# Optimization experiments

Measured on AMD Instinct MI355X. Metric: run time of the kernel, lower is better.

## Reference

```python
"""Hybrid chunk-causal streaming-encoder trunk (YOCO-style dual path).

Layers 0..N_A_LAYERS-1: pre-RMSNorm S5 diagonal state-space mixer (64 groups of 16
channels, each driving a 64-dim complex-diagonal MIMO state, ZOH discretised,
associative scan over positions, Re(C s) + D u, GELU, GLU), then a SwiGLU FFN.
After the last S5 layer (including its FFN) one shared K/V is computed: RMSNorm,
then a single projection to [K1 | K2 | V] with partial rotary on K1/K2.
Layers N_A_LAYERS..DEPTH-1: pre-RMSNorm differential attention (own queries Q1/Q2,
learned lambda, per-head RMSNorm, (1 - lambda_init) scale, output projection)
reading the shared K/V under the block-causal chunk mask, then a SwiGLU FFN.
Final RMSNorm.

Input  x: (BATCH, SEQ, D_MODEL) float32.  Output: (BATCH, SEQ, D_MODEL).
"""
import math
import jax, jax.numpy as jnp
from jax import lax

D_MODEL = 1024
BATCH = 1
SEQ = 16384
DEPTH = 2

CHUNK = 64
N_A_LAYERS = DEPTH // 2
N_B_LAYERS = DEPTH - N_A_LAYERS
SSM_GROUP = 16
N_GROUPS = D_MODEL // SSM_GROUP
SSM_STATE = 64
DT_MIN = 1e-3
DT_MAX = 1e-1
N_HEADS = 8
HEAD_DIM = 64
V_DIM = 2 * HEAD_DIM
ROT_DIM = HEAD_DIM // 4
ROPE_THETA = 500000.0
Q_BLOCK = 128
LAMBDA_INIT_STD = 0.1
FFN_HIDDEN = ((8 * D_MODEL + 3 * 256 - 1) // (3 * 256)) * 256
EPS = 1e-6


def rmsnorm(x, g):
    xf = x.astype(jnp.float32)
    xf = xf * lax.rsqrt(jnp.mean(xf * xf, axis=-1, keepdims=True) + EPS)
    return (xf * g.astype(jnp.float32)).astype(x.dtype)


def apply_partial_rope(x, pos):
    half = ROT_DIM // 2
    inv_freq = ROPE_THETA ** (-jnp.arange(half, dtype=jnp.float32) * 2.0 / ROT_DIM)
    ang = pos.astype(jnp.float32)[:, None] * inv_freq[None, :]
    cos = jnp.cos(ang)[None, :, None, :]
    sin = jnp.sin(ang)[None, :, None, :]
    xf = x.astype(jnp.float32)
    x1 = xf[..., :half]
    x2 = xf[..., half:ROT_DIM]
    rest = xf[..., ROT_DIM:]
    return jnp.concatenate([x1 * cos - x2 * sin, x2 * cos + x1 * sin, rest], axis=-1)


def swiglu(hn, w1, w3, w2):
    return (jax.nn.silu(hn @ w1) * (hn @ w3)) @ w2


def _cdiag_combine(e1, e2):
    a1r, a1i, b1r, b1i = e1
    a2r, a2i, b2r, b2i = e2
    return (a2r * a1r - a2i * a1i,
            a2r * a1i + a2i * a1r,
            a2r * b1r - a2i * b1i + b2r,
            a2r * b1i + a2i * b1r + b2i)


def s5_mixer(u, lam_re, lam_im, log_dt, b_re, b_im, c_re, c_im, d_skip, w_glu):
    f32 = jnp.float32
    bsz, L, _ = u.shape
    uf = u.astype(f32)
    lr, li = lam_re.astype(f32), lam_im.astype(f32)
    dt = jnp.exp(log_dt.astype(f32))[:, None]
    mag = jnp.exp(lr * dt)
    abar_re, abar_im = mag * jnp.cos(li * dt), mag * jnp.sin(li * dt)
    nr, ni = abar_re - 1.0, abar_im
    den = lr * lr + li * li
    fr = (nr * lr + ni * li) / den
    fi = (ni * lr - nr * li) / den
    br, bi = b_re.astype(f32), b_im.astype(f32)
    bb_re = fr[..., None] * br - fi[..., None] * bi
    bb_im = fr[..., None] * bi + fi[..., None] * br
    ug = uf.reshape(bsz, L, N_GROUPS, SSM_GROUP)
    bu_re = jnp.einsum('blgc,gpc->blgp', ug, bb_re)
    bu_im = jnp.einsum('blgc,gpc->blgp', ug, bb_im)
    a_re = jnp.broadcast_to(abar_re, bu_re.shape)
    a_im = jnp.broadcast_to(abar_im, bu_im.shape)
    _, _, s_re, s_im = lax.associative_scan(_cdiag_combine, (a_re, a_im, bu_re, bu_im), axis=1)
    y = (jnp.einsum('blgp,gcp->blgc', s_re, c_re.astype(f32))
         - jnp.einsum('blgp,gcp->blgc', s_im, c_im.astype(f32)))
    y = y.reshape(bsz, L, D_MODEL) + d_skip.astype(f32) * uf
    z = jax.nn.gelu(y)
    za, zb = jnp.split(z @ w_glu.astype(f32), 2, axis=-1)
    return (za * jax.nn.sigmoid(zb)).astype(u.dtype)


def shared_kv(h, kv_norm_g, w_kv, pos):
    bsz, L, _ = h.shape
    kv = rmsnorm(h, kv_norm_g) @ w_kv
    hk = N_HEADS * HEAD_DIM
    k1 = kv[..., :hk].reshape(bsz, L, N_HEADS, HEAD_DIM)
    k2 = kv[..., hk:2 * hk].reshape(bsz, L, N_HEADS, HEAD_DIM)
    v = kv[..., 2 * hk:].reshape(bsz, L, N_HEADS, V_DIM).astype(jnp.float32)
    return apply_partial_rope(k1, pos), apply_partial_rope(k2, pos), v


def diff_attention(hn, k1, k2, v, w_q, lq1, lk1, lq2, lk2, subln_g, w_o, lam_init, pos):
    f32 = jnp.float32
    bsz, L, _ = hn.shape
    hq = N_HEADS * HEAD_DIM
    q = hn @ w_q
    q1 = apply_partial_rope(q[..., :hq].reshape(bsz, L, N_HEADS, HEAD_DIM), pos)
    q2 = apply_partial_rope(q[..., hq:].reshape(bsz, L, N_HEADS, HEAD_DIM), pos)
    lam = (jnp.exp(jnp.sum(lq1.astype(f32) * lk1.astype(f32)))
           - jnp.exp(jnp.sum(lq2.astype(f32) * lk2.astype(f32))) + lam_init)
    nblk = L // Q_BLOCK
    q1b = q1.reshape(bsz, nblk, Q_BLOCK, N_HEADS, HEAD_DIM).transpose(1, 0, 2, 3, 4)
    q2b = q2.reshape(bsz, nblk, Q_BLOCK, N_HEADS, HEAD_DIM).transpose(1, 0, 2, 3, 4)
    qpos = pos.reshape(nblk, Q_BLOCK)
    k_chunk = pos // CHUNK
    scale = HEAD_DIM ** -0.5

    def block(args):
        q1c, q2c, qp = args
        mask = (k_chunk[None, :] <= (qp // CHUNK)[:, None])[None, None]
        s1 = jnp.einsum('bqhd,bkhd->bhqk', q1c, k1) * scale
        s2 = jnp.einsum('bqhd,bkhd->bhqk', q2c, k2) * scale
        p1 = jax.nn.softmax(jnp.where(mask, s1, -jnp.inf), axis=-1)
        p2 = jax.nn.softmax(jnp.where(mask, s2, -jnp.inf), axis=-1)
        return jnp.einsum('bhqk,bkhe->bqhe', p1 - lam * p2, v)

    o = lax.map(block, (q1b, q2b, qpos))
    o = o.transpose(1, 0, 2, 3, 4).reshape(bsz, L, N_HEADS, V_DIM)
    o = rmsnorm(o, subln_g) * (1.0 - lam_init)
    return o.reshape(bsz, L, N_HEADS * V_DIM).astype(hn.dtype) @ w_o


def setup_inputs(seed: int = 0) -> dict:
    key = jax.random.key(seed)
    ks = jax.random.split(key, 32)
    f32 = jnp.float32
    D, F, G, P, C = D_MODEL, FFN_HIDDEN, N_GROUPS, SSM_STATE, SSM_GROUP
    nrm = lambda k, shape, s: jax.random.normal(k, shape, f32) * s
    x = jax.random.normal(ks[0], (BATCH, SEQ, D), f32)
    norm_mix_g = 1.0 + nrm(ks[1], (DEPTH, D), 0.02)
    norm_ffn_g = 1.0 + nrm(ks[2], (DEPTH, D), 0.02)
    ffn_w1 = nrm(ks[3], (DEPTH, D, F), D ** -0.5)
    ffn_w3 = nrm(ks[4], (DEPTH, D, F), D ** -0.5)
    ffn_w2 = nrm(ks[5], (DEPTH, F, D), F ** -0.5)
    ssm_lam_re = -0.5 + nrm(ks[6], (N_A_LAYERS, G, P), 0.01)
    ssm_lam_im = math.pi * jnp.arange(P, dtype=f32)[None, None, :] + nrm(ks[7], (N_A_LAYERS, G, P), 0.01)
    ssm_log_dt = jax.random.uniform(ks[8], (N_A_LAYERS, G), f32, math.log(DT_MIN), math.log(DT_MAX))
    ssm_b_re = nrm(ks[9], (N_A_LAYERS, G, P, C), (0.5 / C) ** 0.5)
    ssm_b_im = nrm(ks[10], (N_A_LAYERS, G, P, C), (0.5 / C) ** 0.5)
    ssm_c_re = nrm(ks[11], (N_A_LAYERS, G, C, P), (0.5 / P) ** 0.5)
    ssm_c_im = nrm(ks[12], (N_A_LAYERS, G, C, P), (0.5 / P) ** 0.5)
    ssm_d = nrm(ks[13], (N_A_LAYERS, D), 1.0)
    ssm_w_glu = nrm(ks[14], (N_A_LAYERS, D, 2 * D), D ** -0.5)
    kv_norm_g = 1.0 + nrm(ks[15], (D,), 0.02)
    w_kv = nrm(ks[16], (D, 2 * N_HEADS * HEAD_DIM + N_HEADS * V_DIM), D ** -0.5)
    attn_w_q = nrm(ks[17], (N_B_LAYERS, D, 2 * N_HEADS * HEAD_DIM), D ** -0.5)
    attn_lq1 = nrm(ks[18], (N_B_LAYERS, HEAD_DIM), LAMBDA_INIT_STD)
    attn_lk1 = nrm(ks[19], (N_B_LAYERS, HEAD_DIM), LAMBDA_INIT_STD)
    attn_lq2 = nrm(ks[20], (N_B_LAYERS, HEAD_DIM), LAMBDA_INIT_STD)
    attn_lk2 = nrm(ks[21], (N_B_LAYERS, HEAD_DIM), LAMBDA_INIT_STD)
    attn_subln_g = 1.0 + nrm(ks[22], (N_B_LAYERS, V_DIM), 0.02)
    attn_w_o = nrm(ks[23], (N_B_LAYERS, N_HEADS * V_DIM, D), (N_HEADS * V_DIM) ** -0.5)
    final_norm_g = 1.0 + nrm(ks[24], (D,), 0.02)
    return {"x": x, "norm_mix_g": norm_mix_g, "norm_ffn_g": norm_ffn_g,
            "ffn_w1": ffn_w1, "ffn_w3": ffn_w3, "ffn_w2": ffn_w2,
            "ssm_lam_re": ssm_lam_re, "ssm_lam_im": ssm_lam_im, "ssm_log_dt": ssm_log_dt,
            "ssm_b_re": ssm_b_re, "ssm_b_im": ssm_b_im, "ssm_c_re": ssm_c_re, "ssm_c_im": ssm_c_im,
            "ssm_d": ssm_d, "ssm_w_glu": ssm_w_glu, "kv_norm_g": kv_norm_g, "w_kv": w_kv,
            "attn_w_q": attn_w_q, "attn_lq1": attn_lq1, "attn_lk1": attn_lk1,
            "attn_lq2": attn_lq2, "attn_lk2": attn_lk2, "attn_subln_g": attn_subln_g,
            "attn_w_o": attn_w_o, "final_norm_g": final_norm_g}


def reference(x, norm_mix_g, norm_ffn_g, ffn_w1, ffn_w3, ffn_w2,
              ssm_lam_re, ssm_lam_im, ssm_log_dt, ssm_b_re, ssm_b_im, ssm_c_re, ssm_c_im,
              ssm_d, ssm_w_glu, kv_norm_g, w_kv,
              attn_w_q, attn_lq1, attn_lk1, attn_lq2, attn_lk2, attn_subln_g, attn_w_o,
              final_norm_g):
    L = x.shape[1]
    pos = jnp.arange(L, dtype=jnp.int32)
    h = x
    k1 = k2 = v = None
    for l in range(DEPTH):
        hn = rmsnorm(h, norm_mix_g[l])
        if l < N_A_LAYERS:
            h = h + s5_mixer(hn, ssm_lam_re[l], ssm_lam_im[l], ssm_log_dt[l],
                             ssm_b_re[l], ssm_b_im[l], ssm_c_re[l], ssm_c_im[l],
                             ssm_d[l], ssm_w_glu[l])
        else:
            if l == N_A_LAYERS:
                k1, k2, v = shared_kv(h, kv_norm_g, w_kv, pos)
            j = l - N_A_LAYERS
            lam_init = 0.8 - 0.6 * math.exp(-0.3 * l)
            h = h + diff_attention(hn, k1, k2, v, attn_w_q[j], attn_lq1[j], attn_lk1[j],
                                   attn_lq2[j], attn_lk2[j], attn_subln_g[j], attn_w_o[j],
                                   lam_init, pos)
        h = h + swiglu(rmsnorm(h, norm_ffn_g[l]), ffn_w1[l], ffn_w3[l], ffn_w2[l])
    return rmsnorm(h, final_norm_g)
```

## Files before the change

### kernel.hip

```cpp
#include <hip/hip_runtime.h>
#include <hip/hip_cooperative_groups.h>
#include <stdint.h>
#include <string.h>
#include <stdio.h>
namespace cg = cooperative_groups;

typedef unsigned short bf16_t;
typedef short bf16x8 __attribute__((ext_vector_type(8)));
typedef float f32x16 __attribute__((ext_vector_type(16)));
typedef float f32x4 __attribute__((ext_vector_type(4)));
typedef float f32x2 __attribute__((ext_vector_type(2)));
typedef unsigned u32x4 __attribute__((ext_vector_type(4)));
typedef unsigned u32x2 __attribute__((ext_vector_type(2)));

#define L_SEQ 16384
#define DM 1024
#define FFN 2816
#define NTHREADS 512
#ifndef REP_ATTN
#define REP_ATTN 1
#endif
#ifndef REP_UP
#define REP_UP 1
#endif
#define REP_GLU 1
#define REP_KVQ 1
#define REP_S5 1
#define REP_SLOC 1
#define REP_PREP 1
#define LDS_BYTES 131072
#define EPSV 1e-6f
#define LAM_INIT 0.35550906759096927f
#define QSCALE 0.18033688011112042f

static constexpr size_t MiB = 1024ull * 1024ull;
static constexpr size_t OFF_WGLU = 0;
static constexpr size_t OFF_WUP0 = 4 * MiB;
static constexpr size_t OFF_WDN0 = 15 * MiB;
static constexpr size_t OFF_WKVQ = 20 * MiB + MiB / 2;
static constexpr size_t OFF_WO = 26 * MiB + MiB / 2;
static constexpr size_t OFF_WUP1 = 28 * MiB + MiB / 2;
static constexpr size_t OFF_WDN1 = 39 * MiB + MiB / 2;
static constexpr size_t OFF_SSQ = 45 * MiB;
static constexpr size_t OFF_A64 = 49 * MiB;
static constexpr size_t OFF_BAR = 49 * MiB + MiB / 2;
static constexpr size_t OFF_A = 50 * MiB;
static constexpr size_t OFF_HN0 = OFF_A;
static constexpr size_t OFF_Z = OFF_A + 32 * MiB;
static constexpr size_t OFF_ACT = OFF_A;
static constexpr size_t OFF_K1 = OFF_A;
static constexpr size_t OFF_K2 = OFF_A + 16 * MiB;
static constexpr size_t OFF_VT = OFF_A + 32 * MiB;
static constexpr size_t OFF_Q1 = OFF_A + 64 * MiB;
static constexpr size_t OFF_Q2 = OFF_A + 80 * MiB;
static constexpr size_t OFF_B = 146 * MiB;
static constexpr size_t OFF_KT = OFF_B;
static constexpr size_t OFF_W1 = OFF_B + 4 * MiB;
static constexpr size_t OFF_W3 = OFF_B + 20 * MiB;
static constexpr size_t OFF_SLOC = OFF_B + 36 * MiB;
static constexpr size_t OFF_SPREV = OFF_B + 44 * MiB;
static constexpr size_t OFF_HB = OFF_B;
static constexpr size_t OFF_ON = OFF_B + 32 * MiB;

struct WJob { const float* src; bf16_t* dst; const float* gain; int K; int N; int ldsrc; int col0; int mode; int rowoff; float scale; int tile0; int ntn; int pad; };

struct Params {
    const float *x, *norm_mix_g, *norm_ffn_g, *ffn_w1, *ffn_w3, *ffn_w2;
    const float *lam_re, *lam_im, *log_dt, *b_re, *b_im, *c_re, *c_im, *ssm_d, *w_glu;
    const float *kv_norm_g, *w_kv, *w_q, *lq1, *lk1, *lq2, *lk2, *subln_g, *w_o, *final_g;
    float* out;
    char* ws;
    WJob jobs[12];
    int njobs; int ntiles_w;
};

__device__ __forceinline__ int get_tid(int wave_s) { int t = wave_s * 64 + (int)__builtin_amdgcn_mbcnt_hi(~0u, __builtin_amdgcn_mbcnt_lo(~0u, 0u)); asm volatile("" : "+v"(t)); return t; }
__device__ __forceinline__ unsigned pk_bf16(float lo, float hi) { unsigned r; asm("v_cvt_pk_bf16_f32 %0, %1, %2" : "=v"(r) : "v"(lo), "v"(hi)); return r; }
__device__ __forceinline__ float bf_lo(unsigned u) { return __uint_as_float(u << 16); }
__device__ __forceinline__ float bf_hi(unsigned u) { return __uint_as_float(u & 0xffff0000u); }
__device__ __forceinline__ float fast_rcp(float x) { return __builtin_amdgcn_rcpf(x); }
__device__ __forceinline__ float fast_exp2(float x) { return __builtin_amdgcn_exp2f(x); }
__device__ __forceinline__ float sigmoidf_(float x) { return fast_rcp(1.0f + fast_exp2(-1.4426950408889634f * x)); }
__device__ __forceinline__ float gelu_tanh(float x) {
// ... 55 lines not shown
#pragma unroll
        for (int mb = 0; mb < 2; ++mb) b1[mb] = *(const bf16x8*)(st + boff + mb * 2048 + ch1);
#pragma unroll
        for (int nb = 0; nb < 4; ++nb)
#pragma unroll
            for (int mb = 0; mb < 2; ++mb) acc[nb][mb] = __builtin_amdgcn_mfma_f32_32x32x16_bf16(a0[nb], b0[mb], acc[nb][mb], 0, 0, 0);
        const int rem = nk - 1 - t;
        if (rem >= 3) asm volatile("s_waitcnt vmcnt(8)" ::: "memory");
        else if (rem == 2) asm volatile("s_waitcnt vmcnt(4)" ::: "memory");
        else asm volatile("s_waitcnt vmcnt(0)" ::: "memory");
        asm volatile("s_waitcnt lgkmcnt(0)" ::: "memory");
        __builtin_amdgcn_s_barrier(); asm volatile("" ::: "memory");
        if (t + 4 < nk) issue(t + 4);
        if (t + 1 < nk) {
            const char* sn = lds + ((t + 1) & 3) * 32768;
#pragma unroll
            for (int nb = 0; nb < 4; ++nb) a0[nb] = *(const bf16x8*)(sn + aoff + nb * 2048 + ch0);
#pragma unroll
            for (int mb = 0; mb < 2; ++mb) b0[mb] = *(const bf16x8*)(sn + boff + mb * 2048 + ch0);
        }
#pragma unroll
        for (int nb = 0; nb < 4; ++nb)
#pragma unroll
            for (int mb = 0; mb < 2; ++mb) acc[nb][mb] = __builtin_amdgcn_mfma_f32_32x32x16_bf16(a1[nb], b1[mb], acc[nb][mb], 0, 0, 0);
    }
    TileCtx c; c.wn = wn; c.wm = wm; c.lane = lane;
    epi(acc, c);
}

template <int NPART>
__device__ __forceinline__ float rstd_from(const float* ssq, int token) {
    float v[NPART];
#pragma unroll
    for (int i = 0; i < NPART; ++i) v[i] = ssq[(size_t)i * L_SEQ + token];
    float s = 0.f;
#pragma unroll
    for (int i = 0; i < NPART; ++i) s += v[i];
    return rsqrtf(s * (1.0f / DM) + EPSV);
}

struct EpiSloc {
    float* dst;
    __device__ __forceinline__ void pre(int, int, int) {}
    __device__ __forceinline__ void operator()(f32x16 (&acc)[4][2], const TileCtx& c) const {
        if (c.wn != 0) return;
        const int lr = c.lane & 31, h = c.lane >> 5;
#pragma unroll
        for (int mb = 0; mb < 2; ++mb) { const int m = c.wm * 64 + mb * 32 + lr;
#pragma unroll
            for (int nb = 0; nb < 4; ++nb)
#pragma unroll
                for (int rq = 0; rq < 4; ++rq) { const int n = nb * 32 + rq * 8 + 4 * h;
                    f32x4 v = {acc[nb][mb][4 * rq], acc[nb][mb][4 * rq + 1], acc[nb][mb][4 * rq + 2], acc[nb][mb][4 * rq + 3]};
                    *(f32x4*)(dst + (size_t)m * 128 + n) = v; } }
    }
};

struct EpiS5 {
    const bf16_t* hn0; const float* dskip; bf16_t* z; int g; int n0;
    __device__ __forceinline__ void pre(int, int, int) {}
    __device__ __forceinline__ void operator()(f32x16 (&acc)[4][2], const TileCtx& c) const {
        const int lr = c.lane & 31, h = c.lane >> 5;
#pragma unroll
        for (int mb = 0; mb < 2; ++mb) { const int j = c.wm * 64 + mb * 32 + lr;
            u32x2 uu[16];
#pragma unroll
            for (int q = 0; q < 16; ++q) { const int n = n0 + c.wn * 128 + (q >> 2) * 32 + (q & 3) * 8 + 4 * h; uu[q] = *(const u32x2*)(hn0 + (size_t)(j * 64 + (n >> 4)) * DM + g * 16 + (n & 15)); }
            asm volatile("" ::: "memory");
#pragma unroll
            for (int q = 0; q < 16; ++q) { const int nb = q >> 2, rq = q & 3; const int n = n0 + c.wn * 128 + nb * 32 + rq * 8 + 4 * h; const int t = n >> 4, cc = n & 15;
                const size_t off = (size_t)(j * 64 + t) * DM + g * 16 + cc; const f32x4 d4 = *(const f32x4*)(dskip + g * 16 + cc);
                const float y0 = acc[nb][mb][4 * rq] + d4[0] * bf_lo(uu[q][0]), y1 = acc[nb][mb][4 * rq + 1] + d4[1] * bf_hi(uu[q][0]);
                const float y2 = acc[nb][mb][4 * rq + 2] + d4[2] * bf_lo(uu[q][1]), y3 = acc[nb][mb][4 * rq + 3] + d4[3] * bf_hi(uu[q][1]);
                u32x2 o; o[0] = pk_bf16(gelu_tanh(y0), gelu_tanh(y1)); o[1] = pk_bf16(gelu_tanh(y2), gelu_tanh(y3));
                *(u32x2*)(z + off) = o; }
            asm volatile("" ::: "memory"); }
    }
};

struct EpiGlu {
    const float* x; float* out; bf16_t* hb; float* ssq; int n0, m0;
    __device__ __forceinline__ void pre(int, int, int) {}
    __device__ __forceinline__ void operator()(f32x16 (&acc)[4][2], const TileCtx& c) const {
        const int lr = c.lane & 31, h = c.lane >> 5;
#pragma unroll
        for (int mb = 0; mb < 2; ++mb) { const int m = m0 + c.wm * 64 + mb * 32 + lr; float s = 0.f;
            const size_t rowoff = (size_t)m * DM + ((n0 + c.wn * 128) >> 1) + 4 * h;
            f32x4 xv[8];
#pragma unroll
            for (int q = 0; q < 8; ++q) xv[q] = *(const f32x4*)(x + rowoff + (q >> 1) * 16 + (q & 1) * 8);
            asm volatile("" ::: "memory");
#pragma unroll
            for (int q = 0; q < 8; ++q) { const int nb = q >> 1, rg = q & 1; const size_t off = rowoff + nb * 16 + rg * 8; f32x4 o;
#pragma unroll
                for (int e = 0; e < 4; ++e) { o[e] = xv[q][e] + acc[nb][mb][rg * 8 + e] * sigmoidf_(acc[nb][mb][rg * 8 + 4 + e]); s += o[e] * o[e]; }
                *(f32x4*)(out + off) = o; u32x2 b; b[0] = pk_bf16(o[0], o[1]); b[1] = pk_bf16(o[2], o[3]); *(u32x2*)(hb + off) = b; }
            asm volatile("" ::: "memory");
            s += __shfl_xor(s, 32);
            if (h == 0) ssq[(size_t)((n0 >> 8) * 2 + c.wn) * L_SEQ + m] = s; }
    }
};

template <int NPART> struct EpiUp {
    const float* ssq; bf16_t* act; int n0, m0; float rsv[2];
    __device__ __forceinline__ void pre(int wm, int lane, int) {
#pragma unroll
        for (int mb = 0; mb < 2; ++mb) rsv[mb] = rstd_from<NPART>(ssq, m0 + wm * 64 + mb * 32 + (lane & 31)); }
    __device__ __forceinline__ void operator()(f32x16 (&acc)[4][2], const TileCtx& c) const {
        const int lr = c.lane & 31, h = c.lane >> 5;
#pragma unroll
        for (int mb = 0; mb < 2; ++mb) { const int m = m0 + c.wm * 64 + mb * 32 + lr; const float rs = rsv[mb];
#pragma unroll
            for (int nb = 0; nb < 4; ++nb)
#pragma unroll
                for (int rg = 0; rg < 2; ++rg) { const int f = ((n0 + c.wn * 128 + nb * 32) >> 1) + rg * 8 + 4 * h; float o[4];
#pragma unroll
                    for (int e = 0; e < 4; ++e) { const float a = acc[nb][mb][rg * 8 + e] * rs, b = acc[nb][mb][rg * 8 + 4 + e] * rs; o[e] = a * sigmoidf_(a) * b; }
                    u32x2 bb; bb[0] = pk_bf16(o[0], o[1]); bb[1] = pk_bf16(o[2], o[3]); *(u32x2*)(act + (size_t)m * FFN + f) = bb; } }
    }
};

struct EpiRes {
    float* out; bf16_t* hb; float* ssq; int n0, m0;
    __device__ __forceinline__ void pre(int, int, int) {}
// ... 93 lines not shown
        f32x2 f; f[0] = (nr * lr + ni * li) / den; f[1] = (ni * lr - nr * li) / den; zf[tid] = f;
    }
    __syncthreads();
    for (int e = tid; e < 1024; e += NTHREADS) {
        const int pp = e >> 4;
        const float br = p.b_re[(size_t)g * 1024 + e], bi = p.b_im[(size_t)g * 1024 + e];
        const f32x2 f = zf[pp]; f32x2 v; v[0] = f[0] * br - f[1] * bi; v[1] = f[0] * bi + f[1] * br; bb[e] = v;
        f32x2 cv; cv[0] = p.c_re[(size_t)g * 1024 + e]; cv[1] = p.c_im[(size_t)g * 1024 + e]; cc[e] = cv;
    }
    __syncthreads();
    bf16_t* kt = (bf16_t*)(p.ws + OFF_KT) + (size_t)g * 127 * 256;
    bf16_t* w1 = (bf16_t*)(p.ws + OFF_W1) + (size_t)g * 128 * 1024;
    bf16_t* w3 = (bf16_t*)(p.ws + OFF_W3) + (size_t)g * 1024 * 128;
    {
        const int cp = tid & 255, c = cp >> 4, c2 = cp & 15, half = tid >> 8;
        float acc[32];
#pragma unroll
        for (int l = 0; l < 32; ++l) acc[l] = 0.f;
        for (int pp = 0; pp < 64; ++pp) {
            const f32x2 cv = cc[c * 64 + pp], bv = bb[pp * 16 + c2];
            const float cbr = cv[0] * bv[0] - cv[1] * bv[1], cbi = cv[0] * bv[1] + cv[1] * bv[0];
#pragma unroll
            for (int l = 0; l < 32; ++l) { const f32x2 a = apow[(half * 32 + l) * 64 + pp]; acc[l] += cbr * a[0] - cbi * a[1]; }
        }
#pragma unroll
        for (int l = 0; l < 32; ++l) kt[(size_t)(63 + half * 32 + l) * 256 + cp] = (bf16_t)(pk_bf16(acc[l], 0.f) & 0xffffu);
        for (int e = tid; e < 63 * 256 / 8; e += NTHREADS) { u32x4 zz = {0u, 0u, 0u, 0u}; *(u32x4*)(kt + e * 8) = zz; }
    }
    for (int q = tid; q < 128 * 128; q += NTHREADS) {
        const int pq = q >> 7, kc = q & 127, tau = kc >> 1, c0 = (kc & 1) * 8, pp = pq & 63, im = pq >> 6;
        const f32x2 a = apow[(63 - tau) * 64 + pp]; float v[8];
#pragma unroll
        for (int e = 0; e < 8; ++e) { const f32x2 b = bb[pp * 16 + c0 + e]; v[e] = im ? (a[0] * b[1] + a[1] * b[0]) : (a[0] * b[0] - a[1] * b[1]); }
        u32x4 o; o[0] = pk_bf16(v[0], v[1]); o[1] = pk_bf16(v[2], v[3]); o[2] = pk_bf16(v[4], v[5]); o[3] = pk_bf16(v[6], v[7]);
        *(u32x4*)(w1 + (size_t)pq * 1024 + kc * 8) = o;
    }
    for (int q = tid; q < 1024 * 16; q += NTHREADS) {
        const int n = q >> 4, p0 = (q & 15) * 8, t = n >> 4, c = n & 15, im = p0 >> 6; float v[8];
#pragma unroll
        for (int e = 0; e < 8; ++e) { const int pp = (p0 + e) & 63; const f32x2 a = apow[(t + 1) * 64 + pp]; const f32x2 cv = cc[c * 64 + pp];
            v[e] = im ? -(cv[0] * a[1] + cv[1] * a[0]) : (cv[0] * a[0] - cv[1] * a[1]); }
        u32x4 o; o[0] = pk_bf16(v[0], v[1]); o[1] = pk_bf16(v[2], v[3]); o[2] = pk_bf16(v[4], v[5]); o[3] = pk_bf16(v[6], v[7]);
        *(u32x4*)(w3 + (size_t)n * 128 + p0) = o;
    }
    if (tid < 64) ((f32x2*)(p.ws + OFF_A64))[g * 64 + tid] = apow[64 * 64 + tid];
    __syncthreads();
}

__device__ __forceinline__ void wtile(const int wave_s, const Params& p, int t, char* lds) {
    int j = 0;
    for (int i = 1; i < p.njobs; ++i) if (t >= p.jobs[i].tile0) j = i;
    const WJob& J = p.jobs[j];
    const int lt = t - J.tile0, kt = lt / J.ntn, nt = lt - kt * J.ntn;
    const int k0 = kt * 64, nl0 = nt * 64;
    float* T = (float*)lds;
    int tid = get_tid(wave_s); asm volatile("" : "+v"(tid));
#pragma unroll
    for (int i = 0; i < 2; ++i) { const int kk = i * 32 + (tid >> 4), n4 = (tid & 15) * 4;
        f32x4 v = *(const f32x4*)(J.src + (size_t)(k0 + kk) * J.ldsrc + J.col0 + nl0 + n4);
        float sc = J.scale; if (J.gain) sc *= J.gain[k0 + kk];
        T[kk * 65 + n4] = v[0] * sc; T[kk * 65 + n4 + 1] = v[1] * sc; T[kk * 65 + n4 + 2] = v[2] * sc; T[kk * 65 + n4 + 3] = v[3] * sc; }
    __syncthreads();
    { const int nn = tid >> 3, kc = (tid & 7) * 8; float v[8];
#pragma unroll
        for (int e = 0; e < 8; ++e) v[e] = T[(kc + e) * 65 + nn];
        const int n = nl0 + nn; int row = (J.mode == 0) ? n : ((n >> 3) * 16 + (n & 7) + (J.mode == 2 ? 8 : 0)); row += J.rowoff;
        u32x4 o; o[0] = pk_bf16(v[0], v[1]); o[1] = pk_bf16(v[2], v[3]); o[2] = pk_bf16(v[4], v[5]); o[3] = pk_bf16(v[6], v[7]);
        *(u32x4*)(J.dst + (size_t)row * J.K + k0 + kc) = o; }
    __syncthreads();
}

__device__ __forceinline__ void rms0_item(const int wave_s, const Params& p, int item) {
    const int lane = get_tid(wave_s) & 63, wid = wave_s;
    bf16_t* hn0 = (bf16_t*)(p.ws + OFF_HN0);
    for (int r = 0; r < 8; ++r) {
        const int row = item * 64 + wid * 8 + r;
        f32x4 v[4]; float s = 0.f;
#pragma unroll
        for (int i = 0; i < 4; ++i) { v[i] = *(const f32x4*)(p.x + (size_t)row * DM + lane * 4 + 256 * i); s += v[i][0] * v[i][0] + v[i][1] * v[i][1] + v[i][2] * v[i][2] + v[i][3] * v[i][3]; }
#pragma unroll
        for (int o = 32; o >= 1; o >>= 1) s += __shfl_xor(s, o);
        const float rs = rsqrtf(s * (1.0f / DM) + EPSV);
#pragma unroll
        for (int i = 0; i < 4; ++i) { const f32x4 g = *(const f32x4*)(p.norm_mix_g + lane * 4 + 256 * i);
            u32x2 o; o[0] = pk_bf16(v[i][0] * rs * g[0], v[i][1] * rs * g[1]); o[1] = pk_bf16(v[i][2] * rs * g[2], v[i][3] * rs * g[3]);
            *(u32x2*)(hn0 + (size_t)row * DM + lane * 4 + 256 * i) = o; }
    }
}

__device__ __forceinline__ void attn_item(const int wave_s, const Params& p, int head, int qb, float lam, char* lds) {
    int tid = get_tid(wave_s); asm volatile("" : "+v"(tid));
    const int lane = tid & 63, wid = tid >> 6;
    const int mp = wid >> 2, g = wid & 3;
    const int lr = lane & 31, h = lane >> 5, sw = (lane >> 1) & 7;
    const bf16_t* K1 = (const bf16_t*)(p.ws + OFF_K1) + (size_t)head * L_SEQ * 64;
    const bf16_t* K2 = (const bf16_t*)(p.ws + OFF_K2) + (size_t)head * L_SEQ * 64;
    const bf16_t* VT = (const bf16_t*)(p.ws + OFF_VT) + (size_t)head * 128 * L_SEQ;
    const bf16_t* Q = (const bf16_t*)(p.ws + (mp ? OFF_Q2 : OFF_Q1)) + (size_t)head * L_SEQ * 64;
    const int q0 = qb * 128 + g * 32;
    bf16x8 qf[4];
#pragma unroll
    for (int s = 0; s < 4; ++s) qf[s] = *(const bf16x8*)(Q + (size_t)(q0 + lr) * 64 + 16 * s + 8 * h);
    const int nkt = 2 * qb + 2;
    const int my_last = 2 * qb + (g >> 1);
    f32x16 O[4];
#pragma unroll
    for (int e = 0; e < 4; ++e)
#pragma unroll
        for (int r = 0; r < 16; ++r) O[e][r] = 0.f;
    float m_run = -1e30f, l_run = 0.f;
    const int lrow = lane >> 3;
    const int ck = (lane & 7) ^ (((wave_s & 1) * 4 + (lane >> 4)) & 7);
    const int cv0 = (lane & 7) ^ (lane >> 4), cv1 = (lane & 7) ^ (4 + (lane >> 4));
    const bf16_t* k1p = K1 + (size_t)(wave_s * 8 + lrow) * 64 + ck * 8;
    const bf16_t* k2p = K2 + (size_t)(wave_s * 8 + lrow) * 64 + ck * 8;
    const bf16_t* v0p = VT + (size_t)(wave_s * 16 + lrow) * L_SEQ + cv0 * 8;
    const bf16_t* v1p = VT + (size_t)(wave_s * 16 + 8 + lrow) * L_SEQ + cv1 * 8;
    auto issue = [&](int kt) {
        char* st = lds + (kt & 3) * 32768;
        __builtin_amdgcn_global_load_lds((const unsigned*)(k1p + (size_t)kt * 4096), (__attribute__((address_space(3))) unsigned*)(st + wave_s * 1024), 16, 0, 0);
        __builtin_amdgcn_global_load_lds((const unsigned*)(k2p + (size_t)kt * 4096), (__attribute__((address_space(3))) unsigned*)(st + 8192 + wave_s * 1024), 16, 0, 0);
        __builtin_amdgcn_global_load_lds((const unsigned*)(v0p + kt * 64), (__attribute__((address_space(3))) unsigned*)(st + 16384 + wave_s * 2048), 16, 0, 0);
        __builtin_amdgcn_global_load_lds((const unsigned*)(v1p + kt * 64), (__attribute__((address_space(3))) unsigned*)(st + 16384 + wave_s * 2048 + 1024), 16, 0, 0);
    };
    issue(0); issue(1);
    if (nkt > 2) issue(2);
    if (nkt > 2) asm volatile("s_waitcnt vmcnt(8)" ::: "memory");
    else asm volatile("s_waitcnt vmcnt(4)" ::: "memory");
    __builtin_amdgcn_s_barrier(); asm volatile("" ::: "memory");
    const int koff_ = mp * 8192 + lr * 128, voff_ = 16384 + lr * 128;
    int chk[4], chv[4];
#pragma unroll
    for (int s = 0; s < 4; ++s) { chk[s] = ((2 * s + h) ^ sw) << 4; chv[s] = chk[s]; }
    bf16x8 kf[8], vf[8];
#pragma unroll
    for (int i = 0; i < 8; ++i) kf[i] = *(const bf16x8*)(lds + koff_ + (i >> 2) * 4096 + chk[i & 3]);
    for (int kt = 0; kt < nkt; ++kt) {
        const bool active = kt <= my_last;
        const char* stg = lds + (kt & 3) * 32768;
// ... 76 lines not shown
            for (int r = 0; r < 16; ++r) { const float o = O[e][r] * inv - ex[((g * 4 + e) * 16 + r) * 64 + lane]; O[e][r] = o; ss += o * o; }
        ss += __shfl_xor(ss, 32);
        const float rs = rsqrtf(ss * (1.0f / 128.0f) + EPSV) * (1.0f - LAM_INIT);
        bf16_t* on = (bf16_t*)(p.ws + OFF_ON) + (size_t)(q0 + lr) * DM + head * 128;
#pragma unroll
        for (int e = 0; e < 4; ++e)
#pragma unroll
            for (int rq = 0; rq < 4; ++rq) { const int ee = e * 32 + rq * 8 + 4 * h; const f32x4 gg = *(const f32x4*)(p.subln_g + ee);
                u32x2 b; b[0] = pk_bf16(O[e][4 * rq] * rs * gg[0], O[e][4 * rq + 1] * rs * gg[1]); b[1] = pk_bf16(O[e][4 * rq + 2] * rs * gg[2], O[e][4 * rq + 3] * rs * gg[3]);
                *(u32x2*)(on + ee) = b; }
    }
    __syncthreads();
}


__device__ __forceinline__ void gbar(const int wave_s, unsigned* ctr, unsigned target) {
    __syncthreads();
    if (get_tid(wave_s) == 0) {
        __builtin_amdgcn_fence(__ATOMIC_RELEASE, "agent");
        asm volatile("s_waitcnt vmcnt(0)" ::: "memory");
        __hip_atomic_fetch_add(ctr, 1u, __ATOMIC_RELAXED, __HIP_MEMORY_SCOPE_AGENT);
        while (__hip_atomic_load(ctr, __ATOMIC_RELAXED, __HIP_MEMORY_SCOPE_AGENT) < target) __builtin_amdgcn_s_sleep(2);
        __builtin_amdgcn_fence(__ATOMIC_ACQUIRE, "agent");
        asm volatile("s_waitcnt vmcnt(0)" ::: "memory");
    }
    __syncthreads();
}


__device__ __forceinline__ bool tile_map(int r, int bid, int nb, int NT, int& nt, int& mt) {
    if (nb == 256) {
        const int x = bid & 7, li = bid >> 3, q = li + 32 * r;
        if (q >= 8 * NT) return false;
        const int mi = q & 3, rest = q >> 2, mg = rest / NT;
        nt = rest - mg * NT; mt = x * 8 + mg * 4 + mi; return true;
    }
    const int t = bid + r * nb; if (t >= NT * 64) return false;
    nt = t % NT; mt = t / NT; return true;
}

__global__ void __launch_bounds__(NTHREADS) mega(const Params p) {
    __shared__ __attribute__((aligned(16))) char lds[LDS_BYTES];
    cg::grid_group grid = cg::this_grid();
    const int wave_s = __builtin_amdgcn_readfirstlane((int)(threadIdx.x >> 6));
    const int nb = gridDim.x, bid = blockIdx.x;
    char* ws = p.ws;
    bf16_t* hn0 = (bf16_t*)(ws + OFF_HN0);
    bf16_t* hb = (bf16_t*)(ws + OFF_HB);
    float* ssq0 = (float*)(ws + OFF_SSQ);
    float* ssq1 = ssq0 + 16 * L_SEQ; float* ssq2 = ssq1 + 16 * L_SEQ; float* ssq3 = ssq2 + 16 * L_SEQ;
    const Seg nul = {nullptr, 0, 0, nullptr, 0, 0};
    unsigned* bar = (unsigned*)(ws + OFF_BAR); unsigned nbar = 0;

    { const int nitems = 64 + p.ntiles_w + 256;
      for (int rep = 0; rep < REP_PREP; ++rep)
      for (int it = bid; it < nitems; it += nb) {
          if (it < 64) s5_tables(wave_s, p, it, lds);
          else if (it < 64 + p.ntiles_w) wtile(wave_s, p, it - 64, lds);
          else rms0_item(wave_s, p, it - 64 - p.ntiles_w);
      } }
    grid.sync();
    for (int rep = 0; rep < REP_SLOC; ++rep)
    for (int g = bid; g < 64; g += nb) {
        Seg s = {(const bf16_t*)(ws + OFF_W1) + (size_t)g * 128 * 1024, 1024, 16, hn0 + g * 16, 65536, 1024};
        EpiSloc e = {(float*)(ws + OFF_SLOC) + (size_t)g * 256 * 128};
        gemm_tile(wave_s, lds, s, 16, nul, 0, e);
    }
    gbar(wave_s, bar, (unsigned)nb * (++nbar));
    for (int rep = 0; rep < REP_S5; ++rep)
    for (int t0 = bid; t0 < 256; t0 += nb) {
        const int t = (nb == 256) ? ((t0 & 7) * 32 + (t0 >> 3)) : t0;
        const int g = t >> 2, i = 3 - (t & 3);
        bf16_t* sprev = (bf16_t*)(ws + OFF_SPREV) + (size_t)t * 256 * 128;
        {
            const int lane_ = get_tid(wave_s) & 63, w_ = wave_s;
            const f32x2 a = ((const f32x2*)(ws + OFF_A64))[g * 64 + lane_];
            const float* sl = (const float*)(ws + OFF_SLOC) + (size_t)g * 256 * 128 + (size_t)(w_ * 32) * 128;
            float xr[32], xi[32];
#pragma unroll
            for (int j = 0; j < 32; ++j) { xr[j] = sl[j * 128 + lane_]; xi[j] = sl[j * 128 + 64 + lane_]; }
            float sr = 0.f, si = 0.f;
#pragma unroll
            for (int j = 0; j < 32; ++j) { const float nr = a[0] * sr - a[1] * si + xr[j], ni = a[0] * si + a[1] * sr + xi[j]; sr = nr; si = ni; }
            f32x2* carry = (f32x2*)lds;
            { f32x2 c; c[0] = sr; c[1] = si; carry[w_ * 64 + lane_] = c; }
            float pr = a[0], pi = a[1];
#pragma unroll
            for (int q = 0; q < 5; ++q) { const float nr = pr * pr - pi * pi, ni = 2.f * pr * pi; pr = nr; pi = ni; }
            __syncthreads();
#pragma unroll
            for (int j = 0; j < 32; ++j) { xr[j] = __builtin_nontemporal_load(sl + j * 128 + lane_); xi[j] = __builtin_nontemporal_load(sl + j * 128 + 64 + lane_); }
            sr = 0.f; si = 0.f;
            for (int v = 0; v < w_; ++v) { const f32x2 c = carry[v * 64 + lane_]; const float nr = pr * sr - pi * si + c[0], ni = pr * si + pi * sr + c[1]; sr = nr; si = ni; }
            bf16_t* sp = sprev + (size_t)(w_ * 32) * 128;
#pragma unroll
            for (int j = 0; j < 32; ++j) {
                sp[j * 128 + lane_] = (bf16_t)(pk_bf16(sr, 0.f) & 0xffffu); sp[j * 128 + 64 + lane_] = (bf16_t)(pk_bf16(si, 0.f) & 0xffffu);
                const float nr = a[0] * sr - a[1] * si + xr[j], ni = a[0] * si + a[1] * sr + xi[j]; sr = nr; si = ni;
            }
            __threadfence();
        }
        __syncthreads();
        Seg s0 = {(const bf16_t*)(ws + OFF_KT) + (size_t)g * 127 * 256 + 63 * 256 + (size_t)(i * 256) * 16, 16, -256, hn0 + g * 16, 65536, 1024};
        Seg s1 = {(const bf16_t*)(ws + OFF_W3) + (size_t)g * 1024 * 128 + (size_t)(i * 256) * 128, 128, 16, sprev, 128, 16};
        EpiS5 e = {hn0, p.ssm_d, (bf16_t*)(ws + OFF_Z), g, i * 256};
        gemm_tile(wave_s, lds, s0, 4 * (i + 1), s1, 2, e);
    }
    gbar(wave_s, bar, (unsigned)nb * (++nbar));
    for (int rep = 0; rep < REP_GLU; ++rep)
    for (int r = 0, nt, mt; tile_map(r, bid, nb, 8, nt, mt); ++r) {
        Seg s = {(const bf16_t*)(ws + OFF_WGLU) + (size_t)nt * 256 * DM, DM, 16, (const bf16_t*)(ws + OFF_Z) + (size_t)mt * 256 * DM, DM, 16};
        EpiGlu e = {p.x, p.out, hb, ssq0, nt * 256, mt * 256};
        gemm_tile(wave_s, lds, s, 16, nul, 0, e);
    }
    gbar(wave_s, bar, (unsigned)nb * (++nbar));
#pragma unroll
    for (int layer = 0; layer < 2; ++layer) {
        if (layer == 1) {
            for (int rep = 0; rep < REP_KVQ; ++rep)
            for (int r = 0, nt, mt; tile_map(r, bid, nb, 12, nt, mt); ++r) {
                Seg s = {(const bf16_t*)(ws + OFF_WKVQ) + (size_t)nt * 256 * DM, DM, 16, hb + (size_t)mt * 256 * DM, DM, 16};
                EpiKvq e = {ssq1, ws, nt * 256, mt * 256, {0.f, 0.f}};
                gemm_tile(wave_s, lds, s, 16, nul, 0, e);
            }
            gbar(wave_s, bar, (unsigned)nb * (++nbar));
            {
                float a1 = 0.f, a2 = 0.f;
                for (int i = 0; i < 64; ++i) { a1 += p.lq1[i] * p.lk1[i]; a2 += p.lq2[i] * p.lk2[i]; }
                const float lam = expf(a1) - expf(a2) + LAM_INIT;
                for (int rep = 0; rep < REP_ATTN; ++rep)
                for (int it = bid; it < 1024; it += nb) {
                    const int head = it & 7, r = it >> 3, rnd = r >> 5, j = r & 31;
                    const int qb = (rnd == 0) ? 127 - j : (rnd == 1) ? 64 + j : (rnd == 2) ? 63 - j : j;
                    attn_item(wave_s, p, head, qb, lam, lds);
                }
            }
            gbar(wave_s, bar, (unsigned)nb * (++nbar));
            for (int r = 0, nt, mt; tile_map(r, bid, nb, 4, nt, mt); ++r) {
                Seg s = {(const bf16_t*)(ws + OFF_WO) + (size_t)nt * 256 * DM, DM, 16, (const bf16_t*)(ws + OFF_ON) + (size_t)mt * 256 * DM, DM, 16};
                EpiRes e = {p.out, hb, ssq2, nt * 256, mt * 256};
                gemm_tile(wave_s, lds, s, 16, nul, 0, e);
            }
            gbar(wave_s, bar, (unsigned)nb * (++nbar));
        }
        {
            const bf16_t* wup = (const bf16_t*)(ws + (layer ? OFF_WUP1 : OFF_WUP0));
            for (int rep = 0; rep < REP_UP; ++rep)
            for (int r = 0, nt, mt; tile_map(r, bid, nb, 22, nt, mt); ++r) {
                Seg s = {wup + (size_t)nt * 256 * DM, DM, 16, hb + (size_t)mt * 256 * DM, DM, 16};
                if (layer == 0) { EpiUp<16> e = {ssq0, (bf16_t*)(ws + OFF_ACT), nt * 256, mt * 256, {0.f, 0.f}}; gemm_tile(wave_s, lds, s, 16, nul, 0, e); }
                else { EpiUp<8> e = {ssq2, (bf16_t*)(ws + OFF_ACT), nt * 256, mt * 256, {0.f, 0.f}}; gemm_tile(wave_s, lds, s, 16, nul, 0, e); }
            }
        }
        gbar(wave_s, bar, (unsigned)nb * (++nbar));
        {
            const bf16_t* wdn = (const bf16_t*)(ws + (layer ? OFF_WDN1 : OFF_WDN0));
            for (int r = 0, nt, mt; tile_map(r, bid, nb, 4, nt, mt); ++r) {
                Seg s = {wdn + (size_t)nt * 256 * FFN, FFN, 16, (const bf16_t*)(ws + OFF_ACT) + (size_t)mt * 256 * FFN, FFN, 16};
                EpiRes e = {p.out, layer ? (bf16_t*)nullptr : hb, layer ? ssq3 : ssq1, nt * 256, mt * 256};
                gemm_tile(wave_s, lds, s, FFN / 64, nul, 0, e);
            }
        }
        gbar(wave_s, bar, (unsigned)nb * (++nbar));
    }
    {
        const int lane = get_tid(wave_s) & 63, wid = wave_s;
        for (int row = bid * 8 + wid; row < L_SEQ; row += nb * 8) {
            float s = 0.f;
            for (int i = 0; i < 8; ++i) s += ssq3[(size_t)i * L_SEQ + row];
            const float rs = rsqrtf(s * (1.0f / DM) + EPSV);
#pragma unroll
            for (int i = 0; i < 4; ++i) { const size_t off = (size_t)row * DM + lane * 4 + 256 * i;
                f32x4 v = *(const f32x4*)(p.out + off); const f32x4 g = *(const f32x4*)(p.final_g + lane * 4 + 256 * i);
                v[0] *= rs * g[0]; v[1] *= rs * g[1]; v[2] *= rs * g[2]; v[3] *= rs * g[3]; *(f32x4*)(p.out + off) = v; }
        }
    }
}

static void add_job(Params& P, int& nt, const float* src, bf16_t* dst, const float* gain, int K, int N, int ld, int col0, int mode, int rowoff, float scale) {
    WJob& J = P.jobs[P.njobs++];
    J.src = src; J.dst = dst; J.gain = gain; J.K = K; J.N = N; J.ldsrc = ld; J.col0 = col0; J.mode = mode; J.rowoff = rowoff; J.scale = scale; J.tile0 = nt; J.ntn = N / 64; J.pad = 0;
    nt += (K / 64) * (N / 64);
}

extern "C" void kernel_launch(void* const* d_in, const int* in_sizes, int n_in, void* d_out, int out_size, void* d_ws, size_t ws_size, hipStream_t stream) {
    Params P; memset(&P, 0, sizeof(P));
    P.x = (const float*)d_in[0]; P.norm_mix_g = (const float*)d_in[1]; P.norm_ffn_g = (const float*)d_in[2];
    P.ffn_w1 = (const float*)d_in[3]; P.ffn_w3 = (const float*)d_in[4]; P.ffn_w2 = (const float*)d_in[5];
    P.lam_re = (const float*)d_in[6]; P.lam_im = (const float*)d_in[7]; P.log_dt = (const float*)d_in[8];
    P.b_re = (const float*)d_in[9]; P.b_im = (const float*)d_in[10]; P.c_re = (const float*)d_in[11]; P.c_im = (const float*)d_in[12];
    P.ssm_d = (const float*)d_in[13]; P.w_glu = (const float*)d_in[14]; P.kv_norm_g = (const float*)d_in[15]; P.w_kv = (const float*)d_in[16];
    P.w_q = (const float*)d_in[17]; P.lq1 = (const float*)d_in[18]; P.lk1 = (const float*)d_in[19]; P.lq2 = (const float*)d_in[20]; P.lk2 = (const float*)d_in[21];
    P.subln_g = (const float*)d_in[22]; P.w_o = (const float*)d_in[23]; P.final_g = (const float*)d_in[24];
    P.out = (float*)d_out; P.ws = (char*)d_ws;
    char* ws = (char*)d_ws; int nt = 0;
    const size_t FW = (size_t)DM * FFN;
    add_job(P, nt, P.w_glu, (bf16_t*)(ws + OFF_WGLU), nullptr, DM, 1024, 2048, 0, 1, 0, 1.0f);
    add_job(P, nt, P.w_glu, (bf16_t*)(ws + OFF_WGLU), nullptr, DM, 1024, 2048, 1024, 2, 0, 1.0f);
    add_job(P, nt, P.ffn_w1, (bf16_t*)(ws + OFF_WUP0), P.norm_ffn_g, DM, FFN, FFN, 0, 1, 0, 1.0f);
    add_job(P, nt, P.ffn_w3, (bf16_t*)(ws + OFF_WUP0), P.norm_ffn_g, DM, FFN, FFN, 0, 2, 0, 1.0f);
    add_job(P, nt, P.ffn_w2, (bf16_t*)(ws + OFF_WDN0), nullptr, FFN, DM, DM, 0, 0, 0, 1.0f);
    add_job(P, nt, P.w_kv, (bf16_t*)(ws + OFF_WKVQ), P.kv_norm_g, DM, 2048, 2048, 0, 0, 0, 1.0f);
    add_job(P, nt, P.w_q, (bf16_t*)(ws + OFF_WKVQ), P.norm_mix_g + DM, DM, 1024, 1024, 0, 0, 2048, QSCALE);
    add_job(P, nt, P.w_o, (bf16_t*)(ws + OFF_WO), nullptr, DM, DM, DM, 0, 0, 0, 1.0f);
    add_job(P, nt, P.ffn_w1 + FW, (bf16_t*)(ws + OFF_WUP1), P.norm_ffn_g + DM, DM, FFN, FFN, 0, 1, 0, 1.0f);
    add_job(P, nt, P.ffn_w3 + FW, (bf16_t*)(ws + OFF_WUP1), P.norm_ffn_g + DM, DM, FFN, FFN, 0, 2, 0, 1.0f);
    add_job(P, nt, P.ffn_w2 + FW, (bf16_t*)(ws + OFF_WDN1), nullptr, FFN, DM, DM, 0, 0, 0, 1.0f);
    P.ntiles_w = nt;
    static int grid_blocks = 0;
    if (!grid_blocks) {
        int dev = 0, cus = 0, per_cu = 0;
        hipGetDevice(&dev);
        hipDeviceGetAttribute(&cus, hipDeviceAttributeMultiprocessorCount, dev);
        hipOccupancyMaxActiveBlocksPerMultiprocessor(&per_cu, mega, NTHREADS, 0);
        if (per_cu < 1) per_cu = 1;
        grid_blocks = cus * 1;
    }
    hipMemsetAsync(ws + OFF_BAR, 0, 256, stream);
    void* args[] = {&P};
    hipError_t e = hipLaunchCooperativeKernel((void*)mega, dim3(grid_blocks), dim3(NTHREADS), args, 0, stream);
    if (e != hipSuccess) fprintf(stderr, "cooperative launch failed: %s (grid %d)\n", hipGetErrorString(e), grid_blocks);
}
```

Measured before the change: 2.453 ms.

## Group-major hn0 layout, fuse S5 carry scan into local GEMM, widen weight tiles

Stores the normalized input hn0 and the S5 activation z in a group-major layout, so the per-group GEMMs read contiguous 16-wide slices instead of strided rows. The intra-chunk state scan is moved into the local-state GEMM stage and operates on an LDS-resident result, removing the global SLOC round trip and the per-tile rescan in the S5 stage. Weight conversion tiles are widened from 64 to 256 columns, and the prep phase gives the S5 table work a dedicated set of blocks. This raises LDS use and changes the GLU GEMM's A-operand strides, which costs some locality in that stage.

```diff
diff --git a/kernel.hip b/kernel.hip
--- a/kernel.hip
+++ b/kernel.hip
@@ -28,7 +28,7 @@
 #define REP_S5 1
 #define REP_SLOC 1
 #define REP_PREP 1
-#define LDS_BYTES 131072
+#define LDS_BYTES 139264
 #define EPSV 1e-6f
 #define LAM_INIT 0.35550906759096927f
 #define QSCALE 0.18033688011112042f
@@ -190,7 +190,7 @@
 #pragma unroll
                 for (int rq = 0; rq < 4; ++rq) { const int n = nb * 32 + rq * 8 + 4 * h;
                     f32x4 v = {acc[nb][mb][4 * rq], acc[nb][mb][4 * rq + 1], acc[nb][mb][4 * rq + 2], acc[nb][mb][4 * rq + 3]};
-                    *(f32x4*)(dst + (size_t)m * 128 + n) = v; } }
+                    *(f32x4*)(dst + m * 132 + n) = v; } }
     }
 };
 
@@ -203,11 +203,11 @@
         for (int mb = 0; mb < 2; ++mb) { const int j = c.wm * 64 + mb * 32 + lr;
             u32x2 uu[16];
 #pragma unroll
-            for (int q = 0; q < 16; ++q) { const int n = n0 + c.wn * 128 + (q >> 2) * 32 + (q & 3) * 8 + 4 * h; uu[q] = *(const u32x2*)(hn0 + (size_t)(j * 64 + (n >> 4)) * DM + g * 16 + (n & 15)); }
+            for (int q = 0; q < 16; ++q) { const int n = n0 + c.wn * 128 + (q >> 2) * 32 + (q & 3) * 8 + 4 * h; uu[q] = *(const u32x2*)(hn0 + (size_t)g * 262144 + (size_t)j * 1024 + n); }
             asm volatile("" ::: "memory");
 #pragma unroll
             for (int q = 0; q < 16; ++q) { const int nb = q >> 2, rq = q & 3; const int n = n0 + c.wn * 128 + nb * 32 + rq * 8 + 4 * h; const int t = n >> 4, cc = n & 15;
-                const size_t off = (size_t)(j * 64 + t) * DM + g * 16 + cc; const f32x4 d4 = *(const f32x4*)(dskip + g * 16 + cc);
+                const size_t off = (size_t)g * 262144 + (size_t)(j * 64 + t) * 16 + cc; const f32x4 d4 = *(const f32x4*)(dskip + g * 16 + cc);
                 const float y0 = acc[nb][mb][4 * rq] + d4[0] * bf_lo(uu[q][0]), y1 = acc[nb][mb][4 * rq + 1] + d4[1] * bf_hi(uu[q][0]);
                 const float y2 = acc[nb][mb][4 * rq + 2] + d4[2] * bf_lo(uu[q][1]), y3 = acc[nb][mb][4 * rq + 3] + d4[3] * bf_hi(uu[q][1]);
                 u32x2 o; o[0] = pk_bf16(gelu_tanh(y0), gelu_tanh(y1)); o[1] = pk_bf16(gelu_tanh(y2), gelu_tanh(y3));
@@ -407,21 +407,26 @@
     for (int i = 1; i < p.njobs; ++i) if (t >= p.jobs[i].tile0) j = i;
     const WJob& J = p.jobs[j];
     const int lt = t - J.tile0, kt = lt / J.ntn, nt = lt - kt * J.ntn;
-    const int k0 = kt * 64, nl0 = nt * 64;
+    const int k0 = kt * 64, nl0 = nt * 256;
     float* T = (float*)lds;
     int tid = get_tid(wave_s); asm volatile("" : "+v"(tid));
-#pragma unroll
-    for (int i = 0; i < 2; ++i) { const int kk = i * 32 + (tid >> 4), n4 = (tid & 15) * 4;
-        f32x4 v = *(const f32x4*)(J.src + (size_t)(k0 + kk) * J.ldsrc + J.col0 + nl0 + n4);
-        float sc = J.scale; if (J.gain) sc *= J.gain[k0 + kk];
-        T[kk * 65 + n4] = v[0] * sc; T[kk * 65 + n4 + 1] = v[1] * sc; T[kk * 65 + n4 + 2] = v[2] * sc; T[kk * 65 + n4 + 3] = v[3] * sc; }
-    __syncthreads();
-    { const int nn = tid >> 3, kc = (tid & 7) * 8; float v[8];
-#pragma unroll
-        for (int e = 0; e < 8; ++e) v[e] = T[(kc + e) * 65 + nn];
+    const int c4 = (tid & 63) * 4, kb = tid >> 6;
+    f32x4 v[8];
+#pragma unroll
+    for (int i = 0; i < 8; ++i) v[i] = *(const f32x4*)(J.src + (size_t)(k0 + kb + 8 * i) * J.ldsrc + J.col0 + nl0 + c4);
+#pragma unroll
+    for (int i = 0; i < 8; ++i) { const int kk = kb + 8 * i; float sc = J.scale; if (J.gain) sc *= J.gain[k0 + kk];
+        T[kk * 257 + c4] = v[i][0] * sc; T[kk * 257 + c4 + 1] = v[i][1] * sc; T[kk * 257 + c4 + 2] = v[i][2] * sc; T[kk * 257 + c4 + 3] = v[i][3] * sc; }
+    __syncthreads();
+    { const int nn = tid >> 1, kh = (tid & 1) * 32;
         const int n = nl0 + nn; int row = (J.mode == 0) ? n : ((n >> 3) * 16 + (n & 7) + (J.mode == 2 ? 8 : 0)); row += J.rowoff;
-        u32x4 o; o[0] = pk_bf16(v[0], v[1]); o[1] = pk_bf16(v[2], v[3]); o[2] = pk_bf16(v[4], v[5]); o[3] = pk_bf16(v[6], v[7]);
-        *(u32x4*)(J.dst + (size_t)row * J.K + k0 + kc) = o; }
+        bf16_t* d = J.dst + (size_t)row * J.K + k0 + kh;
+#pragma unroll
+        for (int q = 0; q < 4; ++q) { float w[8];
+#pragma unroll
+            for (int e = 0; e < 8; ++e) w[e] = T[(kh + q * 8 + e) * 257 + nn];
+            u32x4 o; o[0] = pk_bf16(w[0], w[1]); o[1] = pk_bf16(w[2], w[3]); o[2] = pk_bf16(w[4], w[5]); o[3] = pk_bf16(w[6], w[7]);
+            *(u32x4*)(d + q * 8) = o; } }
     __syncthreads();
 }
 
@@ -439,7 +444,7 @@
 #pragma unroll
         for (int i = 0; i < 4; ++i) { const f32x4 g = *(const f32x4*)(p.norm_mix_g + lane * 4 + 256 * i);
             u32x2 o; o[0] = pk_bf16(v[i][0] * rs * g[0], v[i][1] * rs * g[1]); o[1] = pk_bf16(v[i][2] * rs * g[2], v[i][3] * rs * g[3]);
-            *(u32x2*)(hn0 + (size_t)row * DM + lane * 4 + 256 * i) = o; }
+            { const int col = lane * 4 + 256 * i; *(u32x2*)(hn0 + (size_t)(col >> 4) * 262144 + (size_t)(row >> 6) * 1024 + (row & 63) * 16 + (col & 15)) = o; } }
     }
 }
 
@@ -622,56 +627,54 @@
     const Seg nul = {nullptr, 0, 0, nullptr, 0, 0};
     unsigned* bar = (unsigned*)(ws + OFF_BAR); unsigned nbar = 0;
 
-    { const int nitems = 64 + p.ntiles_w + 256;
-      for (int rep = 0; rep < REP_PREP; ++rep)
-      for (int it = bid; it < nitems; it += nb) {
-          if (it < 64) s5_tables(wave_s, p, it, lds);
-          else if (it < 64 + p.ntiles_w) wtile(wave_s, p, it - 64, lds);
-          else rms0_item(wave_s, p, it - 64 - p.ntiles_w);
+    { const int nwork = p.ntiles_w + 256;
+      for (int rep = 0; rep < REP_PREP; ++rep) {
+          if (nb >= 128) {
+              if (bid < 64) s5_tables(wave_s, p, bid, lds);
+              else for (int it = bid - 64; it < nwork; it += nb - 64) { if (it < p.ntiles_w) wtile(wave_s, p, it, lds); else rms0_item(wave_s, p, it - p.ntiles_w); }
+          } else {
+              for (int it = bid; it < 64 + nwork; it += nb) { if (it < 64) s5_tables(wave_s, p, it, lds); else if (it < 64 + p.ntiles_w) wtile(wave_s, p, it - 64, lds); else rms0_item(wave_s, p, it - 64 - p.ntiles_w); }
+          }
       } }
     grid.sync();
     for (int rep = 0; rep < REP_SLOC; ++rep)
     for (int g = bid; g < 64; g += nb) {
-        Seg s = {(const bf16_t*)(ws + OFF_W1) + (size_t)g * 128 * 1024, 1024, 16, hn0 + g * 16, 65536, 1024};
-        EpiSloc e = {(float*)(ws + OFF_SLOC) + (size_t)g * 256 * 128};
+        Seg s = {(const bf16_t*)(ws + OFF_W1) + (size_t)g * 128 * 1024, 1024, 16, hn0 + (size_t)g * 262144, 1024, 16};
+        EpiSloc e = {(float*)lds};
         gemm_tile(wave_s, lds, s, 16, nul, 0, e);
+        __syncthreads();
+        {
+            const int lane_ = get_tid(wave_s) & 63, w_ = wave_s;
+            const f32x2 a = ((const f32x2*)(ws + OFF_A64))[g * 64 + lane_];
+            const float* sl = (const float*)lds + (w_ * 32) * 132;
+            float sr = 0.f, si = 0.f;
+#pragma unroll
+            for (int j = 0; j < 32; ++j) { const float xr = sl[j * 132 + lane_], xi = sl[j * 132 + 64 + lane_]; const float nr = a[0] * sr - a[1] * si + xr, ni = a[0] * si + a[1] * sr + xi; sr = nr; si = ni; }
+            f32x2* carry = (f32x2*)(lds + 135168);
+            { f32x2 c; c[0] = sr; c[1] = si; carry[w_ * 64 + lane_] = c; }
+            float pr = a[0], pi = a[1];
+#pragma unroll
+            for (int q = 0; q < 5; ++q) { const float nr = pr * pr - pi * pi, ni = 2.f * pr * pi; pr = nr; pi = ni; }
+            __syncthreads();
+            sr = 0.f; si = 0.f;
+            for (int v = 0; v < w_; ++v) { const f32x2 c = carry[v * 64 + lane_]; const float nr = pr * sr - pi * si + c[0], ni = pr * si + pi * sr + c[1]; sr = nr; si = ni; }
+            bf16_t* sp = (bf16_t*)(ws + OFF_SPREV) + (size_t)g * 256 * 128 + (size_t)(w_ * 32) * 128;
+#pragma unroll
+            for (int j = 0; j < 32; ++j) {
+                sp[j * 128 + lane_] = (bf16_t)(pk_bf16(sr, 0.f) & 0xffffu); sp[j * 128 + 64 + lane_] = (bf16_t)(pk_bf16(si, 0.f) & 0xffffu);
+                const float xr = sl[j * 132 + lane_], xi = sl[j * 132 + 64 + lane_];
+                const float nr = a[0] * sr - a[1] * si + xr, ni = a[0] * si + a[1] * sr + xi; sr = nr; si = ni;
+            }
+        }
+        __syncthreads();
     }
     gbar(wave_s, bar, (unsigned)nb * (++nbar));
     for (int rep = 0; rep < REP_S5; ++rep)
     for (int t0 = bid; t0 < 256; t0 += nb) {
         const int t = (nb == 256) ? ((t0 & 7) * 32 + (t0 >> 3)) : t0;
         const int g = t >> 2, i = 3 - (t & 3);
-        bf16_t* sprev = (bf16_t*)(ws + OFF_SPREV) + (size_t)t * 256 * 128;
-        {
-            const int lane_ = get_tid(wave_s) & 63, w_ = wave_s;
-            const f32x2 a = ((const f32x2*)(ws + OFF_A64))[g * 64 + lane_];
-            const float* sl = (const float*)(ws + OFF_SLOC) + (size_t)g * 256 * 128 + (size_t)(w_ * 32) * 128;
-            float xr[32], xi[32];
-#pragma unroll
-            for (int j = 0; j < 32; ++j) { xr[j] = sl[j * 128 + lane_]; xi[j] = sl[j * 128 + 64 + lane_]; }
-            float sr = 0.f, si = 0.f;
-#pragma unroll
-            for (int j = 0; j < 32; ++j) { const float nr = a[0] * sr - a[1] * si + xr[j], ni = a[0] * si + a[1] * sr + xi[j]; sr = nr; si = ni; }
-            f32x2* carry = (f32x2*)lds;
-            { f32x2 c; c[0] = sr; c[1] = si; carry[w_ * 64 + lane_] = c; }
-            float pr = a[0], pi = a[1];
-#pragma unroll
-            for (int q = 0; q < 5; ++q) { const float nr = pr * pr - pi * pi, ni = 2.f * pr * pi; pr = nr; pi = ni; }
-            __syncthreads();
-#pragma unroll
-            for (int j = 0; j < 32; ++j) { xr[j] = __builtin_nontemporal_load(sl + j * 128 + lane_); xi[j] = __builtin_nontemporal_load(sl + j * 128 + 64 + lane_); }
-            sr = 0.f; si = 0.f;
-            for (int v = 0; v < w_; ++v) { const f32x2 c = carry[v * 64 + lane_]; const float nr = pr * sr - pi * si + c[0], ni = pr * si + pi * sr + c[1]; sr = nr; si = ni; }
-            bf16_t* sp = sprev + (size_t)(w_ * 32) * 128;
-#pragma unroll
-            for (int j = 0; j < 32; ++j) {
-                sp[j * 128 + lane_] = (bf16_t)(pk_bf16(sr, 0.f) & 0xffffu); sp[j * 128 + 64 + lane_] = (bf16_t)(pk_bf16(si, 0.f) & 0xffffu);
-                const float nr = a[0] * sr - a[1] * si + xr[j], ni = a[0] * si + a[1] * sr + xi[j]; sr = nr; si = ni;
-            }
-            __threadfence();
-        }
-        __syncthreads();
-        Seg s0 = {(const bf16_t*)(ws + OFF_KT) + (size_t)g * 127 * 256 + 63 * 256 + (size_t)(i * 256) * 16, 16, -256, hn0 + g * 16, 65536, 1024};
+        const bf16_t* sprev = (const bf16_t*)(ws + OFF_SPREV) + (size_t)g * 256 * 128;
+        Seg s0 = {(const bf16_t*)(ws + OFF_KT) + (size_t)g * 127 * 256 + 63 * 256 + (size_t)(i * 256) * 16, 16, -256, hn0 + (size_t)g * 262144, 1024, 16};
         Seg s1 = {(const bf16_t*)(ws + OFF_W3) + (size_t)g * 1024 * 128 + (size_t)(i * 256) * 128, 128, 16, sprev, 128, 16};
         EpiS5 e = {hn0, p.ssm_d, (bf16_t*)(ws + OFF_Z), g, i * 256};
         gemm_tile(wave_s, lds, s0, 4 * (i + 1), s1, 2, e);
@@ -679,7 +682,7 @@
     gbar(wave_s, bar, (unsigned)nb * (++nbar));
     for (int rep = 0; rep < REP_GLU; ++rep)
     for (int r = 0, nt, mt; tile_map(r, bid, nb, 8, nt, mt); ++r) {
-        Seg s = {(const bf16_t*)(ws + OFF_WGLU) + (size_t)nt * 256 * DM, DM, 16, (const bf16_t*)(ws + OFF_Z) + (size_t)mt * 256 * DM, DM, 16};
+        Seg s = {(const bf16_t*)(ws + OFF_WGLU) + (size_t)nt * 256 * DM, DM, 16, (const bf16_t*)(ws + OFF_Z) + (size_t)mt * 256 * 16, 16, 262144};
         EpiGlu e = {p.x, p.out, hb, ssq0, nt * 256, mt * 256};
         gemm_tile(wave_s, lds, s, 16, nul, 0, e);
     }
@@ -749,8 +752,8 @@
 
 static void add_job(Params& P, int& nt, const float* src, bf16_t* dst, const float* gain, int K, int N, int ld, int col0, int mode, int rowoff, float scale) {
     WJob& J = P.jobs[P.njobs++];
-    J.src = src; J.dst = dst; J.gain = gain; J.K = K; J.N = N; J.ldsrc = ld; J.col0 = col0; J.mode = mode; J.rowoff = rowoff; J.scale = scale; J.tile0 = nt; J.ntn = N / 64; J.pad = 0;
-    nt += (K / 64) * (N / 64);
+    J.src = src; J.dst = dst; J.gain = gain; J.K = K; J.N = N; J.ldsrc = ld; J.col0 = col0; J.mode = mode; J.rowoff = rowoff; J.scale = scale; J.tile0 = nt; J.ntn = N / 256; J.pad = 0;
+    nt += (K / 64) * (N / 256);
 }
 
 extern "C" void kernel_launch(void* const* d_in, const int* in_sizes, int n_in, void* d_out, int out_size, void* d_ws, size_t ws_size, hipStream_t stream) {
```

Result: faster. 2.386 ms (-2.7%).
